# Performance work log

Hardware: AMD Instinct MI355X
Metric: run time of the kernel (lower is better)

## Reference

```python
"""Hybrid chunk-causal streaming-encoder block (1 layer) with parallel gated token mixers.

Inputs:
  x : (BATCH, SEQ, D_MODEL) float32 residual stream
  p : (DEPTH, BATCH, SEQ, 256) float32 per-layer input embeddings
  plus per-layer parameters stacked along a leading DEPTH axis and a final norm gain.
Output: (BATCH, SEQ, D_MODEL) float32.

Per layer:
  h = RMSNorm(x)
  one combined input projection h @ w_in -> [diff q | diff k | diff v | MLA c_q | MLA c_kv | MLA k_rope | gate A | gate B]
  branch A: differential attention (partial rotary on first quarter of head dims, theta 5e5)
  branch B: multi-head latent attention (low-rank q and kv, decoupled shared rotary key)
  each branch projected to D_MODEL, merged by per-channel sigmoid gates, one output projection, residual add
  SwiGLU FFN (pre-RMSNorm), residual add
  per-layer embedding: (p[i] @ w_ple) * sigmoid(RMSNorm(x) @ w_ple_gate + b), residual add
Final RMSNorm.
All attention is chunk-causal: key chunk index <= query chunk index (CHUNK = 64).
"""
import math
import jax, jax.numpy as jnp
from jax import lax
import numpy as np

D_MODEL = 1024
BATCH = 16
SEQ = 2048
DEPTH = 1

CHUNK = 64
Q_BLOCK = 128
NORM_EPS = 1e-6
NEG_INF = -1e30

DIFF_HEAD_DIM = 64
DIFF_HEADS = D_MODEL // (2 * DIFF_HEAD_DIM)
DIFF_V_DIM = 2 * DIFF_HEAD_DIM
DIFF_ROT_DIM = DIFF_HEAD_DIM // 4
ROPE_THETA = 500000.0

MLA_HEADS = 8
MLA_NOPE_DIM = 64
MLA_ROPE_DIM = 32
MLA_V_DIM = 64
MLA_Q_LORA = 3 * D_MODEL // 8
MLA_KV_LORA = D_MODEL // 4
MLA_ROPE_THETA = 10000.0

FFN_HIDDEN = ((8 * D_MODEL + 3 * 256 - 1) // (3 * 256)) * 256

PLE_DIM = 256

IN_SPLITS = (
    2 * DIFF_HEADS * DIFF_HEAD_DIM,
    2 * DIFF_HEADS * DIFF_HEAD_DIM,
    DIFF_HEADS * DIFF_V_DIM,
    MLA_Q_LORA,
    MLA_KV_LORA,
    MLA_ROPE_DIM,
    D_MODEL,
    D_MODEL,
)
IN_COLS = sum(IN_SPLITS)
IN_SPLIT_POINTS = [int(c) for c in np.cumsum(IN_SPLITS)[:-1]]


def rmsnorm(x, g):
    xf = x.astype(jnp.float32)
    y = xf * lax.rsqrt(jnp.mean(xf * xf, axis=-1, keepdims=True) + NORM_EPS)
    return (y * g.astype(jnp.float32)).astype(x.dtype)


def apply_rope(x, rot_dim, theta):
    """Rotary (rotate-half) on the first rot_dim channels of x: (B, S, H, d)."""
    seq = x.shape[1]
    half = rot_dim // 2
    pos = jnp.arange(seq, dtype=jnp.float32)
    inv_freq = theta ** (-(jnp.arange(0, rot_dim, 2, dtype=jnp.float32) / rot_dim))
    ang = pos[:, None] * inv_freq[None, :]
    cos = jnp.cos(ang)[None, :, None, :]
    sin = jnp.sin(ang)[None, :, None, :]
    xr = x[..., :rot_dim].astype(jnp.float32)
    x1, x2 = xr[..., :half], xr[..., half:]
    rot = jnp.concatenate([x1 * cos - x2 * sin, x2 * cos + x1 * sin], axis=-1).astype(x.dtype)
    return jnp.concatenate([rot, x[..., rot_dim:]], axis=-1)


def chunk_mask(q_start, seq):
    """(Q_BLOCK, seq) boolean: key chunk <= query chunk."""
    q_chunk = (q_start + jnp.arange(Q_BLOCK)) // CHUNK
    k_chunk = jnp.arange(seq) // CHUNK
    return k_chunk[None, :] <= q_chunk[:, None]


def masked_softmax(scores, mask):
    s = jnp.where(mask, scores.astype(jnp.float32), NEG_INF)
    return jax.nn.softmax(s, axis=-1)


def blocks_to_seq(o):
    """(NB, B, H, Q_BLOCK, d) -> (B, S, H, d)."""
    nb, b, h, qb, d = o.shape
    return jnp.transpose(o, (1, 0, 3, 2, 4)).reshape(b, nb * qb, h, d)


def diff_attention(q1, q2, k1, k2, v, lam):
    """q*, k*: (B, H, S, d); v: (B, H, S, 2d); lam: scalar. Returns (B, S, H, 2d)."""
    seq = q1.shape[2]
    scale = DIFF_HEAD_DIM ** -0.5

    def block(i):
        s0 = i * Q_BLOCK
        mask = chunk_mask(s0, seq)
        qb1 = lax.dynamic_slice_in_dim(q1, s0, Q_BLOCK, axis=2)
        qb2 = lax.dynamic_slice_in_dim(q2, s0, Q_BLOCK, axis=2)
        a1 = masked_softmax(jnp.einsum('bhqd,bhkd->bhqk', qb1, k1).astype(jnp.float32) * scale, mask)
        a2 = masked_softmax(jnp.einsum('bhqd,bhkd->bhqk', qb2, k2).astype(jnp.float32) * scale, mask)
        w = (a1 - lam * a2).astype(v.dtype)
        return jnp.einsum('bhqk,bhkd->bhqd', w, v)

    return blocks_to_seq(lax.map(block, jnp.arange(seq // Q_BLOCK)))


def mla_attention(q_nope, q_rope, k_nope, k_rope, v):
    """q_nope,k_nope: (B,H,S,dn); q_rope: (B,H,S,dr); k_rope: (B,S,dr) shared; v: (B,H,S,dv)."""
    seq = q_nope.shape[2]
    scale = (MLA_NOPE_DIM + MLA_ROPE_DIM) ** -0.5

    def block(i):
        s0 = i * Q_BLOCK
        mask = chunk_mask(s0, seq)
        qn = lax.dynamic_slice_in_dim(q_nope, s0, Q_BLOCK, axis=2)
        qr = lax.dynamic_slice_in_dim(q_rope, s0, Q_BLOCK, axis=2)
        s = (jnp.einsum('bhqd,bhkd->bhqk', qn, k_nope).astype(jnp.float32)
             + jnp.einsum('bhqr,bkr->bhqk', qr, k_rope).astype(jnp.float32)) * scale
        a = masked_softmax(s, mask).astype(v.dtype)
        return jnp.einsum('bhqk,bhkd->bhqd', a, v)

    return blocks_to_seq(lax.map(block, jnp.arange(seq // Q_BLOCK)))


def setup_inputs(seed: int = 0) -> dict:
    key = jax.random.key(seed)
    ks = jax.random.split(key, 32)
    f32 = jnp.float32

    def nrm(k, shape, scale):
        return jax.random.normal(k, shape, f32) * scale

    def gain(k, shape):
        return 1.0 + 0.05 * jax.random.normal(k, shape, f32)

    L, D = DEPTH, D_MODEL
    return {
        "x": nrm(ks[0], (BATCH, SEQ, D), 1.0),
        "p": nrm(ks[1], (DEPTH, BATCH, SEQ, PLE_DIM), 1.0),
        "attn_norm": gain(ks[2], (L, D)),
        "w_in": nrm(ks[3], (L, D, IN_COLS), D ** -0.5),
        "b_gate": nrm(ks[4], (L, 2, D), 0.1),
        "lam_q1": nrm(ks[5], (L, DIFF_HEAD_DIM), 0.1),
        "lam_k1": nrm(ks[6], (L, DIFF_HEAD_DIM), 0.1),
        "lam_q2": nrm(ks[7], (L, DIFF_HEAD_DIM), 0.1),
        "lam_k2": nrm(ks[8], (L, DIFF_HEAD_DIM), 0.1),
        "diff_subln": gain(ks[9], (L, DIFF_V_DIM)),
        "w_o_diff": nrm(ks[10], (L, DIFF_HEADS * DIFF_V_DIM, D), (DIFF_HEADS * DIFF_V_DIM) ** -0.5),
        "q_norm": gain(ks[11], (L, MLA_Q_LORA)),
        "w_uq": nrm(ks[12], (L, MLA_Q_LORA, MLA_HEADS * (MLA_NOPE_DIM + MLA_ROPE_DIM)), MLA_Q_LORA ** -0.5),
        "kv_norm": gain(ks[13], (L, MLA_KV_LORA)),
        "w_ukv": nrm(ks[14], (L, MLA_KV_LORA, MLA_HEADS * (MLA_NOPE_DIM + MLA_V_DIM)), MLA_KV_LORA ** -0.5),
        "w_o_mla": nrm(ks[15], (L, MLA_HEADS * MLA_V_DIM, D), (MLA_HEADS * MLA_V_DIM) ** -0.5),
        "w_out": nrm(ks[16], (L, D, D), D ** -0.5),
        "ffn_norm": gain(ks[17], (L, D)),
        "w_ffn_gate": nrm(ks[18], (L, D, FFN_HIDDEN), D ** -0.5),
        "w_ffn_up": nrm(ks[19], (L, D, FFN_HIDDEN), D ** -0.5),
        "w_ffn_down": nrm(ks[20], (L, FFN_HIDDEN, D), FFN_HIDDEN ** -0.5),
        "ple_norm": gain(ks[21], (L, D)),
        "w_ple_gate": nrm(ks[22], (L, D, D), D ** -0.5),
        "b_ple_gate": nrm(ks[23], (L, D), 0.1),
        "w_ple": nrm(ks[24], (L, PLE_DIM, D), PLE_DIM ** -0.5),
        "final_norm": gain(ks[25], (D,)),
    }


def reference(x, p, attn_norm, w_in, b_gate, lam_q1, lam_k1, lam_q2, lam_k2, diff_subln,
              w_o_diff, q_norm, w_uq, kv_norm, w_ukv, w_o_mla, w_out, ffn_norm,
              w_ffn_gate, w_ffn_up, w_ffn_down, ple_norm, w_ple_gate, b_ple_gate, w_ple,
              final_norm):
    B, S, _ = x.shape
    for i in range(DEPTH):
        h = rmsnorm(x, attn_norm[i])
        proj = jnp.einsum('bsd,dc->bsc', h, w_in[i])
        dq, dk, dv, cq, ckv, kr, ga, gb = jnp.split(proj, IN_SPLIT_POINTS, axis=-1)

        dq = apply_rope(dq.reshape(B, S, 2 * DIFF_HEADS, DIFF_HEAD_DIM), DIFF_ROT_DIM, ROPE_THETA)
        dk = apply_rope(dk.reshape(B, S, 2 * DIFF_HEADS, DIFF_HEAD_DIM), DIFF_ROT_DIM, ROPE_THETA)
        dq = jnp.transpose(dq.reshape(B, S, DIFF_HEADS, 2, DIFF_HEAD_DIM), (3, 0, 2, 1, 4))
        dk = jnp.transpose(dk.reshape(B, S, DIFF_HEADS, 2, DIFF_HEAD_DIM), (3, 0, 2, 1, 4))
        dv = jnp.transpose(dv.reshape(B, S, DIFF_HEADS, DIFF_V_DIM), (0, 2, 1, 3))
        lam_init = 0.8 - 0.6 * math.exp(-0.3 * i)
        lam = (jnp.exp(jnp.sum(lam_q1[i].astype(jnp.float32) * lam_k1[i].astype(jnp.float32)))
               - jnp.exp(jnp.sum(lam_q2[i].astype(jnp.float32) * lam_k2[i].astype(jnp.float32)))
               + lam_init)
        od = diff_attention(dq[0], dq[1], dk[0], dk[1], dv, lam)
        od = rmsnorm(od, diff_subln[i]) * (1.0 - lam_init)
        out_a = jnp.einsum('bsc,cd->bsd', od.reshape(B, S, DIFF_HEADS * DIFF_V_DIM), w_o_diff[i])

        q = jnp.einsum('bsr,rc->bsc', rmsnorm(cq, q_norm[i]), w_uq[i])
        q = q.reshape(B, S, MLA_HEADS, MLA_NOPE_DIM + MLA_ROPE_DIM)
        q_nope = jnp.transpose(q[..., :MLA_NOPE_DIM], (0, 2, 1, 3))
        q_rope = jnp.transpose(apply_rope(q[..., MLA_NOPE_DIM:], MLA_ROPE_DIM, MLA_ROPE_THETA), (0, 2, 1, 3))
        kv = jnp.einsum('bsr,rc->bsc', rmsnorm(ckv, kv_norm[i]), w_ukv[i])
        kv = kv.reshape(B, S, MLA_HEADS, MLA_NOPE_DIM + MLA_V_DIM)
        k_nope = jnp.transpose(kv[..., :MLA_NOPE_DIM], (0, 2, 1, 3))
        v_mla = jnp.transpose(kv[..., MLA_NOPE_DIM:], (0, 2, 1, 3))
        k_rope = apply_rope(kr[:, :, None, :], MLA_ROPE_DIM, MLA_ROPE_THETA)[:, :, 0, :]
        om = mla_attention(q_nope, q_rope, k_nope, k_rope, v_mla)
        out_b = jnp.einsum('bsc,cd->bsd', om.reshape(B, S, MLA_HEADS * MLA_V_DIM), w_o_mla[i])

        merged = jax.nn.sigmoid(ga + b_gate[i, 0]) * out_a + jax.nn.sigmoid(gb + b_gate[i, 1]) * out_b
        x = x + jnp.einsum('bsd,de->bse', merged, w_out[i])

        h = rmsnorm(x, ffn_norm[i])
        hid = jax.nn.silu(jnp.einsum('bsd,df->bsf', h, w_ffn_gate[i])) * jnp.einsum('bsd,df->bsf', h, w_ffn_up[i])
        x = x + jnp.einsum('bsf,fd->bsd', hid, w_ffn_down[i])

        h = rmsnorm(x, ple_norm[i])
        gate = jax.nn.sigmoid(jnp.einsum('bsd,de->bse', h, w_ple_gate[i]) + b_ple_gate[i])
        x = x + jnp.einsum('bsp,pd->bsd', p[i], w_ple[i]) * gate

    return rmsnorm(x, final_norm)
```

## Files before the change

kernel.hip:

```cpp
#include <hip/hip_runtime.h>
#include <hip/hip_cooperative_groups.h>
#include <cstdio>
#include <cstdint>
namespace cg = cooperative_groups;

constexpr int M_TOK = 32768, SEQ_LEN = 2048;
constexpr float NEPS = 1e-6f;
constexpr float LOG2E_F = 1.4426950408889634f;
constexpr float QS_D = 0.125f * LOG2E_F;
constexpr float QS_M = 0.10206207261596575f * LOG2E_F;
namespace pg8 {
#define PG8_LAS __attribute__((address_space(3)))
typedef unsigned short bf16_t;
typedef short bf16x8 __attribute__((ext_vector_type(8)));
typedef float f32x4 __attribute__((ext_vector_type(4)));
typedef unsigned u32x4 __attribute__((ext_vector_type(4)));
constexpr int BM = 256, BK = 64, HALF = 128, HTB = HALF * BK * 2  , STAGE_BYTES = 8 * HTB, NXCD = 8, WGM = 8;

__host__ __device__ __forceinline__ int lds_byte(int r, int c) { const int st = (r >> 4) * 2 + (c >> 5), rr = r & 15, cc = c & 31, ob = rr * 64 + cc * 2; return st * 1024 + (ob ^ (((ob >> 9) & 1) << 5)); }
__host__ __device__ __forceinline__ void stage_rc(int b, int& R, int& C) { const int st = b / 1024, sb = b % 1024, swz = sb ^ (((sb >> 9) & 1) << 5); R = (st >> 1) * 16 + swz / 64; C = (st & 1) * 32 + (swz % 64) / 2; }
__host__ __device__ __forceinline__ int perm32(int rho) { const int n = rho >> 4, i = rho & 15; return 8 * (i >> 2) + 4 * n + (i & 3); }

struct Unit { int pm, pn; };
struct Gemm { const bf16_t* A; const bf16_t* Bt; int M, N, K; };
// ... 21 lines not shown
__device__ __forceinline__ void ld8(const bf16_t* p, f32x4& a, f32x4& b) { const u32x4 w = *(const u32x4*)p;
    a[0] = __uint_as_float(w.x << 16); a[1] = __uint_as_float(w.x & 0xffff0000u); a[2] = __uint_as_float(w.y << 16); a[3] = __uint_as_float(w.y & 0xffff0000u);
    b[0] = __uint_as_float(w.z << 16); b[1] = __uint_as_float(w.z & 0xffff0000u); b[2] = __uint_as_float(w.w << 16); b[3] = __uint_as_float(w.w & 0xffff0000u); }
__device__ __forceinline__ void up8(const u32x4 w, f32x4& a, f32x4& b) {
    a[0] = __uint_as_float(w.x << 16); a[1] = __uint_as_float(w.x & 0xffff0000u); a[2] = __uint_as_float(w.y << 16); a[3] = __uint_as_float(w.y & 0xffff0000u);
    b[0] = __uint_as_float(w.z << 16); b[1] = __uint_as_float(w.z & 0xffff0000u); b[2] = __uint_as_float(w.w << 16); b[3] = __uint_as_float(w.w & 0xffff0000u); }
__device__ __forceinline__ float sigm(float x) { return __builtin_amdgcn_rcpf(1.f + __expf(-x)); }
__device__ __forceinline__ f32x4 sigm4(f32x4 x) { f32x4 o; o[0] = sigm(x[0]); o[1] = sigm(x[1]); o[2] = sigm(x[2]); o[3] = sigm(x[3]); return o; }
__device__ __forceinline__ float quad_sum(float s) { s += __shfl_xor(s, 16); s += __shfl_xor(s, 32); return s; }
__device__ __forceinline__ float sq4(f32x4 v) { return (v[0] * v[0] + v[1] * v[1]) + (v[2] * v[2] + v[3] * v[3]); }
__device__ __forceinline__ f32x4 rope4(f32x4 v, f32x4 t) { f32x4 o; o[0] = v[0] * t[0] - v[1] * t[1]; o[1] = v[1] * t[0] + v[0] * t[1]; o[2] = v[2] * t[2] - v[3] * t[3]; o[3] = v[3] * t[2] + v[2] * t[3]; return o; }
#define EPI_FENCE() asm volatile("" ::: "memory")
#define EPI_LOOP_AM _Pragma("unroll") for (int ai = 0; ai < 2; ++ai) _Pragma("unroll") for (int m = 0; m < 4; ++m)

struct EpiInProj {
    static constexpr bool PERM = true, AFTER_DRAIN = false;
    bf16_t *QD, *KD, *VD, *SA, *SB, *CKV, *CQ, *KR; float *SSQ, *SSKV; const float* bgate; const float* tabD; const float* tabM;
    __device__ __forceinline__ void operator()(const f32x4 (&acc)[2][2][4][2], const Unit& u, int wr, int wc, int fr, int fq) const {
        const int pn = u.pn, rbase = u.pm * BM + wr * 64 + fr, lc = wc * 32 + fq * 8;
        if (pn < 8) {
            bf16_t* dst = (pn < 4 ? QD : KD) + (pn & 3) * 256 + lc; const float sc = pn < 4 ? QS_D : 1.f;
            const bool rp = ((wc & 1) == 0) && (fq < 2);
            EPI_LOOP_AM { const int row = rbase + ai * HALF + m * 16; f32x4 t0 = {1.f, 0.f, 1.f, 0.f}, t1 = t0;
                if (rp) { const f32x4* tp = (const f32x4*)(tabD + ((size_t)(row & (SEQ_LEN - 1)) * 8 + 4 * fq) * 2); t0 = tp[0]; t1 = tp[1]; }
#pragma unroll
                for (int bj = 0; bj < 2; ++bj) st8(dst + (size_t)row * 1024 + bj * HALF, rope4(acc[ai][bj][m][0], t0) * sc, rope4(acc[ai][bj][m][1], t1) * sc);
                EPI_FENCE(); }
        } else if (pn < 12) {
            bf16_t* dst = VD + (pn - 8) * 256 + lc;
            EPI_LOOP_AM { const int row = rbase + ai * HALF + m * 16;
#pragma unroll
// ... 15 lines not shown
            EPI_LOOP_AM { const int row = rbase + ai * HALF + m * 16; float s = 0.f;
#pragma unroll
                for (int bj = 0; bj < 2; ++bj) { st8(CQ + (size_t)row * 384 + bj * HALF + lc, acc[ai][bj][m][0], acc[ai][bj][m][1]); s += sq4(acc[ai][bj][m][0]) + sq4(acc[ai][bj][m][1]); }
                s = quad_sum(s); if (fq == 0) SSQ[(size_t)row * 8 + wc] = s; }
        } else {
            EPI_LOOP_AM { const int row = rbase + ai * HALF + m * 16;
                st8(CQ + (size_t)row * 384 + 256 + lc, acc[ai][0][m][0], acc[ai][0][m][1]);
                float s = sq4(acc[ai][0][m][0]) + sq4(acc[ai][0][m][1]); s = quad_sum(s); if (fq == 0) SSQ[(size_t)row * 8 + 4 + wc] = s;
                if (wc == 0) { const f32x4* tp = (const f32x4*)(tabM + ((size_t)(row & (SEQ_LEN - 1)) * 16 + 4 * fq) * 2);
                    st8(KR + (size_t)row * 32 + fq * 8, rope4(acc[ai][1][m][0], tp[0]), rope4(acc[ai][1][m][1], tp[1])); }
                EPI_FENCE(); }
        }
    }
};
struct EpiQUp {
    static constexpr bool PERM = true, AFTER_DRAIN = false;
    const float* SSQ; const float* tabM; bf16_t* QM;
    __device__ __forceinline__ void operator()(const f32x4 (&acc)[2][2][4][2], const Unit& u, int wr, int wc, int fr, int fq) const {
        const int rbase = u.pm * BM + wr * 64 + fr, c0 = u.pn * BM + wc * 32 + fq * 8;
        const int hl0 = c0 % 96, hl1 = (c0 + HALF) % 96;
        EPI_LOOP_AM { const int row = rbase + ai * HALF + m * 16;
            const f32x4 s0 = *(const f32x4*)(SSQ + (size_t)row * 8), s1 = *(const f32x4*)(SSQ + (size_t)row * 8 + 4);
            const float rstd = __builtin_amdgcn_rsqf(((s0[0] + s0[1]) + (s0[2] + s0[3]) + (s1[0] + s1[1]) + (s1[2] + s1[3])) * (1.f / 384.f) + NEPS) * QS_M;
            const float* tb = tabM + (size_t)(row & (SEQ_LEN - 1)) * 32;
#pragma unroll
            for (int bj = 0; bj < 2; ++bj) { const int hl = bj ? hl1 : hl0; const bool rp = hl >= 64; const f32x4 id = {1.f, 0.f, 1.f, 0.f};
                const f32x4* tp = (const f32x4*)(tb + (rp ? hl - 64 : 0)); const f32x4 t0 = rp ? tp[0] : id, t1 = rp ? tp[1] : id;
                st8(QM + (size_t)row * 768 + c0 + bj * HALF, rope4(acc[ai][bj][m][0] * rstd, t0), rope4(acc[ai][bj][m][1] * rstd, t1)); EPI_FENCE(); }
            }
    }
};
struct EpiKVUp {
    static constexpr bool PERM = true, AFTER_DRAIN = false;
    const float* SSKV; bf16_t* KVM;
    __device__ __forceinline__ void operator()(const f32x4 (&acc)[2][2][4][2], const Unit& u, int wr, int wc, int fr, int fq) const {
        const int rbase = u.pm * BM + wr * 64 + fr, c0 = u.pn * BM + wc * 32 + fq * 8;
        EPI_LOOP_AM { const int row = rbase + ai * HALF + m * 16;
            const f32x4 s0 = *(const f32x4*)(SSKV + (size_t)row * 4);
            const float rstd = __builtin_amdgcn_rsqf(((s0[0] + s0[1]) + (s0[2] + s0[3])) * (1.f / 256.f) + NEPS);
#pragma unroll
            for (int bj = 0; bj < 2; ++bj) st8(KVM + (size_t)row * 1024 + c0 + bj * HALF, acc[ai][bj][m][0] * rstd, acc[ai][bj][m][1] * rstd);
            EPI_FENCE(); }
    }
};
struct EpiOutA {
    static constexpr bool PERM = true, AFTER_DRAIN = false;
    const bf16_t* SA; bf16_t* T;
    __device__ __forceinline__ void operator()(const f32x4 (&acc)[2][2][4][2], const Unit& u, int wr, int wc, int fr, int fq) const {
        const int rbase = u.pm * BM + wr * 64 + fr, c0 = u.pn * BM + wc * 32 + fq * 8;
#pragma unroll
        for (int ai = 0; ai < 2; ++ai) { u32x4 g[4][2];
#pragma unroll
            for (int m = 0; m < 4; ++m)
#pragma unroll
                for (int bj = 0; bj < 2; ++bj) g[m][bj] = __builtin_nontemporal_load((const u32x4*)(SA + (size_t)(rbase + ai * HALF + m * 16) * 1024 + c0 + bj * HALF));
            EPI_FENCE();
#pragma unroll
            for (int m = 0; m < 4; ++m)
#pragma unroll
                for (int bj = 0; bj < 2; ++bj) { f32x4 g0, g1; up8(g[m][bj], g0, g1); st8(T + (size_t)(rbase + ai * HALF + m * 16) * 1024 + c0 + bj * HALF, acc[ai][bj][m][0] * g0, acc[ai][bj][m][1] * g1); }
            EPI_FENCE(); }
    }
};
struct EpiOutB {
    static constexpr bool PERM = true, AFTER_DRAIN = false;
    const bf16_t* SB; const bf16_t* T; bf16_t* MG;
    __device__ __forceinline__ void operator()(const f32x4 (&acc)[2][2][4][2], const Unit& u, int wr, int wc, int fr, int fq) const {
        const int rbase = u.pm * BM + wr * 64 + fr, c0 = u.pn * BM + wc * 32 + fq * 8;
#pragma unroll
        for (int ai = 0; ai < 2; ++ai) { u32x4 g[4][2], t[4][2];
#pragma unroll
            for (int m = 0; m < 4; ++m)
#pragma unroll
                for (int bj = 0; bj < 2; ++bj) { const size_t o = (size_t)(rbase + ai * HALF + m * 16) * 1024 + c0 + bj * HALF; g[m][bj] = __builtin_nontemporal_load((const u32x4*)(SB + o)); t[m][bj] = *(const u32x4*)(T + o); }
            EPI_FENCE();
#pragma unroll
            for (int m = 0; m < 4; ++m)
#pragma unroll
                for (int bj = 0; bj < 2; ++bj) { f32x4 g0, g1, t0, t1; up8(g[m][bj], g0, g1); up8(t[m][bj], t0, t1);
                    st8(MG + (size_t)(rbase + ai * HALF + m * 16) * 1024 + c0 + bj * HALF, t0 + acc[ai][bj][m][0] * g0, t1 + acc[ai][bj][m][1] * g1); }
            EPI_FENCE(); }
    }
};
template <bool RES_BF16> struct EpiResid {
    static constexpr bool PERM = true, AFTER_DRAIN = false;
    const void* res; bf16_t* xb; float* SS;
    __device__ __forceinline__ void operator()(const f32x4 (&acc)[2][2][4][2], const Unit& u, int wr, int wc, int fr, int fq) const {
        const int rbase = u.pm * BM + wr * 64 + fr, c0 = u.pn * BM + wc * 32 + fq * 8;
        if constexpr (RES_BF16) {
#pragma unroll
            for (int ai = 0; ai < 2; ++ai) { u32x4 r[4][2];
#pragma unroll
                for (int m = 0; m < 4; ++m)
#pragma unroll
                    for (int bj = 0; bj < 2; ++bj) r[m][bj] = *(const u32x4*)((const bf16_t*)res + (size_t)(rbase + ai * HALF + m * 16) * 1024 + c0 + bj * HALF);
                EPI_FENCE();
#pragma unroll
                for (int m = 0; m < 4; ++m) { const int row = rbase + ai * HALF + m * 16; float s = 0.f;
#pragma unroll
                    for (int bj = 0; bj < 2; ++bj) { f32x4 r0, r1; up8(r[m][bj], r0, r1); const f32x4 v0 = r0 + acc[ai][bj][m][0], v1 = r1 + acc[ai][bj][m][1];
// ... 11 lines not shown
                        for (int bj = 0; bj < 2; ++bj) { const float* p = (const float*)res + (size_t)(rbase + ai * HALF + (2 * mp + mm) * 16) * 1024 + c0 + bj * HALF; r[mm][bj][0] = __builtin_nontemporal_load((const f32x4*)p); r[mm][bj][1] = __builtin_nontemporal_load((const f32x4*)(p + 4)); }
                    EPI_FENCE();
#pragma unroll
                    for (int mm = 0; mm < 2; ++mm) { const int m = 2 * mp + mm, row = rbase + ai * HALF + m * 16; float s = 0.f;
#pragma unroll
                        for (int bj = 0; bj < 2; ++bj) { const f32x4 v0 = r[mm][bj][0] + acc[ai][bj][m][0], v1 = r[mm][bj][1] + acc[ai][bj][m][1];
                            st8(xb + (size_t)row * 1024 + c0 + bj * HALF, v0, v1); s += sq4(v0) + sq4(v1); }
                        s = quad_sum(s); if (fq == 0) SS[(size_t)row * 16 + u.pn * 4 + wc] = s; }
                    EPI_FENCE(); }
        }
    }
};
__device__ __forceinline__ float rstd16(const float* ss) { const f32x4 a = *(const f32x4*)ss, b = *(const f32x4*)(ss + 4), c = *(const f32x4*)(ss + 8), d = *(const f32x4*)(ss + 12);
    const f32x4 t = (a + b) + (c + d); return __builtin_amdgcn_rsqf(((t[0] + t[1]) + (t[2] + t[3])) * (1.f / 1024.f) + NEPS); }
struct EpiSwiGLU {
    static constexpr bool PERM = true, AFTER_DRAIN = false;
    const float* SS; bf16_t* HID;
    __device__ __forceinline__ void operator()(const f32x4 (&acc)[2][2][4][2], const Unit& u, int wr, int wc, int fr, int fq) const {
        const int rbase = u.pm * BM + wr * 64 + fr, c0 = u.pn * HALF + wc * 32 + fq * 8;
        EPI_LOOP_AM { const int row = rbase + ai * HALF + m * 16; const float rstd = rstd16(SS + (size_t)row * 16);
            const f32x4 g0 = acc[ai][0][m][0] * rstd, g1 = acc[ai][0][m][1] * rstd, u0 = acc[ai][1][m][0] * rstd, u1 = acc[ai][1][m][1] * rstd;
            st8(HID + (size_t)row * 2816 + c0, g0 * sigm4(g0) * u0, g1 * sigm4(g1) * u1);
            EPI_FENCE(); }
    }
};
struct EpiPleA {
    static constexpr bool PERM = true, AFTER_DRAIN = false;
    bf16_t* T;
    __device__ __forceinline__ void operator()(const f32x4 (&acc)[2][2][4][2], const Unit& u, int wr, int wc, int fr, int fq) const {
        const int rbase = u.pm * BM + wr * 64 + fr, c0 = u.pn * BM + wc * 32 + fq * 8;
        EPI_LOOP_AM { const int row = rbase + ai * HALF + m * 16;
#pragma unroll
            for (int bj = 0; bj < 2; ++bj) st8(T + (size_t)row * 1024 + c0 + bj * HALF, acc[ai][bj][m][0], acc[ai][bj][m][1]); }
    }
};
struct EpiPleB {
    static constexpr bool PERM = true, AFTER_DRAIN = false;
    const float* SS2; const float* bias; const bf16_t* X2; const bf16_t* T2; bf16_t* X3; float* SS3;
    __device__ __forceinline__ void operator()(const f32x4 (&acc)[2][2][4][2], const Unit& u, int wr, int wc, int fr, int fq) const {
        const int rbase = u.pm * BM + wr * 64 + fr, c0 = u.pn * BM + wc * 32 + fq * 8;
#pragma unroll
        for (int ai = 0; ai < 2; ++ai)
#pragma unroll
          for (int mp = 0; mp < 2; ++mp) { u32x4 x[2][2], t[2][2]; float rs[2];
#pragma unroll
            for (int mm = 0; mm < 2; ++mm) { const int row = rbase + ai * HALF + (2 * mp + mm) * 16;
#pragma unroll
                for (int bj = 0; bj < 2; ++bj) { const size_t o = (size_t)row * 1024 + c0 + bj * HALF; x[mm][bj] = *(const u32x4*)(X2 + o); t[mm][bj] = *(const u32x4*)(T2 + o); }
                rs[mm] = rstd16(SS2 + (size_t)row * 16); }
            EPI_FENCE();
#pragma unroll
            for (int mm = 0; mm < 2; ++mm) { const int m = 2 * mp + mm, row = rbase + ai * HALF + m * 16; float s = 0.f;
// ... 50 lines not shown
        if (wr == 1) PG8_BAR;
        PG8_WAIT_V(2); PG8_BAR;
        PG8_STAGE(PG8_SB(1, 0), cB + kstep, voffB); PG8_STAGE(PG8_SA(1, 0), cA + kstep, voffA); PG8_STAGE(PG8_SB(1, 1), cB + hstep + kstep, voffB);
        PG8_WAIT_V(6); PG8_BAR;
    } else {
        PG8_STAGE(PG8_SB(0, 0), cB, voffB); PG8_STAGE(PG8_SA(0, 0), cA, voffA); PG8_STAGE(PG8_SB(0, 1), cB + hstep, voffB); PG8_STAGE(PG8_SA(0, 1), cA + hstep, voffA);
        if (wr == 1) PG8_BAR;
        PG8_WAIT_V(4); PG8_BAR;
        PG8_STAGE(PG8_SB(1, 0), cB + kstep, voffB); PG8_STAGE(PG8_SA(1, 0), cA + kstep, voffA); PG8_STAGE(PG8_SB(1, 1), cB + hstep + kstep, voffB);
        PG8_WAIT_V(6); PG8_BAR;
    }
    for (;;) {
        const bool has_next = S.next(ui + 1, nxt);
        const char* nA = has_next ? (const char*)g.A + (size_t)nxt.pm * tstep : cA; const char* nB = has_next ? (const char*)g.Bt + (size_t)nxt.pn * tstep : cB;
        for (int t = 0; t < nt; t += 2) {
            const bool last = (t == nt - 2);
            const char* a1 = cA + (size_t)(t + 1) * kstep;
            const char* a2 = last ? nA : cA + (size_t)(t + 2) * kstep; const char* b2 = last ? nB : cB + (size_t)(t + 2) * kstep;
            const char* a3 = a2 + kstep; const char* b3 = b2 + kstep;
            if (last && has_next) S.a_ready(nxt);
            if constexpr (SP2) {
            PG8_LDB(B0, 0, 0); PG8_LDB(B1, 0, 1); PG8_SCHED; PG8_LDA(At, 0, 0); PG8_STAGE(PG8_SA(1, 1), a1 + hstep, voffA);
            PG8_WAIT_V(8); PG8_WAIT_L(0); PG8_BAR; PG8_MMA(0, 0, At, B0); PG8_MMA(0, 1, At, B1); PG8_BAR; PG8_SCHED;
            PG8_LDA(At, 0, 1); PG8_STAGE(PG8_SB(0, 0), b2, voffB); PG8_STAGE(PG8_SB(0, 1), b2 + hstep, voffB); PG8_STAGE(PG8_SA(0, 0), a2, voffA);
            PG8_WAIT_V(8); PG8_WAIT_L(0); PG8_BAR; PG8_MMA(1, 0, At, B0); PG8_MMA(1, 1, At, B1); PG8_BAR; PG8_SCHED;
            PG8_LDB(B0, 1, 0); PG8_LDB(B1, 1, 1); PG8_SCHED; PG8_LDA(At, 1, 0); PG8_STAGE(PG8_SA(0, 1), a2 + hstep, voffA);
            PG8_WAIT_V(8); PG8_WAIT_L(0); PG8_BAR; PG8_MMA(0, 0, At, B0); PG8_MMA(0, 1, At, B1); PG8_BAR; PG8_SCHED;
            PG8_LDA(At, 1, 1); PG8_STAGE(PG8_SB(1, 0), b3, voffB); PG8_STAGE(PG8_SB(1, 1), b3 + hstep, voffB); PG8_STAGE(PG8_SA(1, 0), a3, voffA);
            PG8_WAIT_V(8); PG8_WAIT_L(0); PG8_BAR; PG8_MMA(1, 0, At, B0); PG8_MMA(1, 1, At, B1); PG8_BAR; PG8_SCHED;
            } else {
// ... 213 lines not shown
                    o2[i] = __builtin_amdgcn_mfma_f32_32x32x16_bf16(vf, __builtin_bit_cast(bf16x8, pwb[ks]), o2[i], 0, 0, 0);
                }
        }
        if (t + 1 < NT) DF_STORE(bf ^ 1);
        __syncthreads();
    }
#undef DF_LOAD
#undef DF_STORE
    const float li1 = __builtin_amdgcn_rcpf(swap_sum(l1)), c2 = lam * __builtin_amdgcn_rcpf(swap_sum(l2)); float ss = 0.f;
#pragma unroll
    for (int i = 0; i < 4; ++i)
#pragma unroll
        for (int r = 0; r < 16; ++r) { const float v = o1[i][r] * li1 - o2[i][r] * c2; o1[i][r] = v; ss += v * v; }
    ss = swap_sum(ss);
    const float rstd = __builtin_amdgcn_rsqf(ss * (1.f / 128.f) + NEPS) * 0.8f;
    bf16_t* op = OD + qrow * 1024 + h * 128 + 4 * hi;
#pragma unroll
    for (int i = 0; i < 4; ++i)
#pragma unroll
        for (int rq = 0; rq < 4; ++rq) { const int dv = 32 * i + 8 * rq; const f32x4 g = *(const f32x4*)(subln + dv + 4 * hi);
            u32x2 w; w.x = pg8::pk2(o1[i][4 * rq] * rstd * g[0], o1[i][4 * rq + 1] * rstd * g[1]); w.y = pg8::pk2(o1[i][4 * rq + 2] * rstd * g[2], o1[i][4 * rq + 3] * rstd * g[3]);
            *(u32x2*)(op + dv) = w; }
}
__device__ __forceinline__ void mla_unit(ATT_LAS char* lds, int b, int h, int qb, const bf16_t* QM, const bf16_t* KVM, const bf16_t* KR, bf16_t* OM) {
    int tid_ = threadIdx.x; asm volatile("" : "+v"(tid_)); const int tid = tid_, lane = tid & 63, wid = __builtin_amdgcn_readfirstlane(tid >> 6), r32 = lane & 31, hi = lane >> 5;
    const size_t row0 = (size_t)b * SEQ_LEN, qrow = row0 + qb * 256 + wid * 32 + r32;
    const int NT = 4 * qb + 4, myNT = 4 * qb + (wid >> 1) + 1;
    f32x16 o[2]; float li;
    attn_pass<96, 64, true>(lds, QM + qrow * 768 + h * 96 + hi * 8, KVM + row0 * 1024 + h * 128, KR + row0 * 32, KVM + row0 * 1024 + h * 128 + 64, NT, myNT, o, li);
    bf16_t* op = OM + qrow * 512 + h * 64 + 4 * hi;
#pragma unroll
    for (int i = 0; i < 2; ++i)
#pragma unroll
        for (int rq = 0; rq < 4; ++rq) { const int dv = 32 * i + 8 * rq;
            u32x2 w; w.x = pg8::pk2(o[i][4 * rq] * li, o[i][4 * rq + 1] * li); w.y = pg8::pk2(o[i][4 * rq + 2] * li, o[i][4 * rq + 3] * li);
            *(u32x2*)(op + dv) = w; }
}
}
#define LAS __attribute__((address_space(3)))
typedef unsigned short bf16;
typedef float f32x4 __attribute__((ext_vector_type(4)));
typedef unsigned v4u __attribute__((ext_vector_type(4)));
typedef unsigned v2u __attribute__((ext_vector_type(2)));
constexpr int NWAVES = 8, LDS_BYTES = 147456;
constexpr size_t MiB = 1ull << 20;
constexpr size_t WS_TABD = 0, WS_TABM = 128 * 1024, WS_LAM = 384 * 1024, WS_BAR = 512 * 1024;
constexpr size_t WS_SSQ = 1 * MiB, WS_SSKV = 2 * MiB, WS_SS1 = 3 * MiB, WS_SS2 = 5 * MiB, WS_SS3 = 7 * MiB;
constexpr size_t WS_WIN = 10 * MiB, WS_WGU = WS_WIN + 5888ull * 1024 * 2, WS_WDN = WS_WGU + 5632ull * 1024 * 2, WS_WOD = WS_WDN + 1024ull * 2816 * 2, WS_WOUT = WS_WOD + 2 * MiB,
                 WS_WPG = WS_WOUT + 2 * MiB, WS_WOM = WS_WPG + 2 * MiB, WS_WUQ = WS_WOM + 1 * MiB, WS_WUKV = WS_WUQ + 768ull * 384 * 2, WS_WPLE = WS_WUKV + 1024ull * 256 * 2, WS_WEND = WS_WPLE + 1024ull * 256 * 2;
static_assert(WS_WEND <= 47 * MiB, "weights");
constexpr size_t WS_PB = 47 * MiB;
constexpr size_t WS_XN = 64 * MiB, WS_QM = 64 * MiB, WS_X1B = 64 * MiB;
constexpr size_t WS_QD = 128 * MiB, WS_KD = 192 * MiB, WS_VD = 256 * MiB, WS_KVM = 320 * MiB;
constexpr size_t WS_T = 192 * MiB, WS_MG = 320 * MiB;
constexpr size_t WS_HID = 128 * MiB, WS_X2B = 304 * MiB;
constexpr size_t WS_X3B = 384 * MiB, WS_T2B = 448 * MiB;
constexpr size_t WS_CKV = 384 * MiB, WS_CQ = 400 * MiB, WS_KR = 424 * MiB, WS_OM = 426 * MiB;
constexpr size_t WS_END = 512 * MiB;

#define XB_TMO      128
#define XB_XCNT(j)  (256  + 64 * (j))
#define XB_XSUB(j)  (1280 + 64 * (j))
#define XB_XGEN(j)  (2304 + 64 * (j))
#define XB_TOP      3328
#define XB_TOPGEN   3392
#define XCD_BAR_WORDS 3456
#define XB_SPIN_CAP (1u << 18)

__device__ __forceinline__ unsigned xb_ld(unsigned* p)              { return __hip_atomic_load(p, __ATOMIC_RELAXED, __HIP_MEMORY_SCOPE_AGENT); }
__device__ __forceinline__ unsigned xb_add(unsigned* p, unsigned v) { return __hip_atomic_fetch_add(p, v, __ATOMIC_RELAXED, __HIP_MEMORY_SCOPE_AGENT); }
__device__ __forceinline__ unsigned xb_xcc_id() { return (unsigned)__builtin_amdgcn_s_getreg((3 << 11) | 20) & 0xFu; }
#define XB_SPIN(cond, bar) do { unsigned _sp = 0; while (cond) { __builtin_amdgcn_s_sleep(1); \
// ... 119 lines not shown
#define Wple WSP(bf16, WS_WPLE)
#define PB WSP(bf16, WS_PB)
#define XN WSP(bf16, WS_XN)
#define QM WSP(bf16, WS_QM)
#define X1B WSP(bf16, WS_X1B)
#define QD WSP(bf16, WS_QD)
#define KD WSP(bf16, WS_KD)
#define VD WSP(bf16, WS_VD)
#define KVM WSP(bf16, WS_KVM)
#define MG WSP(bf16, WS_MG)
#define HID WSP(bf16, WS_HID)
#define X2B WSP(bf16, WS_X2B)
#define CKV WSP(bf16, WS_CKV)
#define CQ WSP(bf16, WS_CQ)
#define KR WSP(bf16, WS_KR)
#define OM WSP(bf16, WS_OM)
#define TBUF WSP(bf16, WS_T)
#define X3B WSP(bf16, WS_X3B)
#define T2B WSP(bf16, WS_T2B)
#define SA ((bf16*)a.out)
#define SB ((bf16*)a.out + (size_t)M_TOK * 1024)
template <class E> __device__ __forceinline__ void run_gemm(LAS unsigned char* lds, const bf16* A, const bf16* Bt, int N, int K, const E& e) {
    asm volatile("" : "+s"(K));
    pg8::Gemm g{A, Bt, M_TOK, N, K}; pg8::StaticOrder S; S.init(M_TOK, N, (int)gridDim.x, (int)blockIdx.x);
    pg8::gemm_phase<E, pg8::StaticOrder, true, true>(lds, g, S, e);
}

__global__ void __launch_bounds__(NWAVES * 64, 2) fwd_megakernel(Args a) {
    extern __shared__ __attribute__((aligned(16))) unsigned char lds_raw[];
    cg::grid_group grid = cg::this_grid();
    LAS unsigned char* lds = (LAS unsigned char*)lds_raw;
    int tid0_ = threadIdx.x; asm volatile("" : "+v"(tid0_)); const int tid = tid0_, lane = tid & 63, wave = __builtin_amdgcn_readfirstlane(tid >> 6);
    const int G = gridDim.x, gw = blockIdx.x * NWAVES + wave, NGW = G * NWAVES;
    volatile LAS unsigned* bst = (volatile LAS unsigned*)(lds + (LDS_BYTES - 64));
    if (tid < 2) bst[tid] = 0u;
    __syncthreads();
    const XcdBarrier xbar = xcd_barrier_post((unsigned*)(a.ws + WS_BAR), bst);
#if !defined(SKIP_P0)
    {
        LAS float* scr = (LAS float*)(lds + wave * 8448);
        constexpr int I0 = 16 * 184, I1 = I0 + 16 * 176, I2 = I1 + 44 * 32, I3 = I2 + 512, I4 = I3 + 512, I5 = I4 + 512, I6 = I5 + 256, I7 = I6 + 144, I8 = I7 + 128, I9 = I8 + 128;
        for (int it = gw; it < I9; it += NGW) {
            if (it < I0)      wprep_item(1, a.w_in, nullptr, 5792, 1024, 5888, nullptr, Win, it, scr, lane);
            else if (it < I1) wprep_item(3, a.w_ffn_gate, a.w_ffn_up, 2816, 1024, 5632, a.ffn_norm, Wgu, it - I0, scr, lane);
            else if (it < I2) wprep_item(0, a.w_ffn_down, nullptr, 1024, 2816, 1024, nullptr, Wdn, it - I1, scr, lane);
            else if (it < I3) wprep_item(0, a.w_o_diff, nullptr, 1024, 1024, 1024, nullptr, Wod, it - I2, scr, lane);
            else if (it < I4) wprep_item(0, a.w_out, nullptr, 1024, 1024, 1024, nullptr, Wout, it - I3, scr, lane);
            else if (it < I5) wprep_item(0, a.w_ple_gate, nullptr, 1024, 1024, 1024, a.ple_norm, Wpg, it - I4, scr, lane);
            else if (it < I6) wprep_item(0, a.w_o_mla, nullptr, 1024, 512, 1024, nullptr, Wom, it - I5, scr, lane);
            else if (it < I7) wprep_item(2, a.w_uq, nullptr, 768, 384, 768, a.q_norm, Wuq, it - I6, scr, lane);
            else if (it < I8) wprep_item(0, a.w_ukv, nullptr, 1024, 256, 1024, a.kv_norm, Wukv, it - I7, scr, lane);
            else              wprep_item(0, a.w_ple, nullptr, 1024, 256, 1024, nullptr, Wple, it - I8, scr, lane);
        }
        for (int r0 = gw * 4; r0 < M_TOK; r0 += NGW * 4) {
            f32x4 v[4][4]; float s[4];
#pragma unroll
            for (int q = 0; q < 4; ++q) { const f32x4* xr = (const f32x4*)(a.x + (size_t)(r0 + q) * 1024) + lane; s[q] = 0.f;
#pragma unroll
                for (int j = 0; j < 4; ++j) v[q][j] = __builtin_nontemporal_load(xr + 64 * j); }
            f32x4 pq[4];
#pragma unroll
            for (int q = 0; q < 4; ++q) pq[q] = __builtin_nontemporal_load((const f32x4*)(a.p + (size_t)(r0 + q) * 256) + lane);
#pragma unroll
            for (int q = 0; q < 4; ++q) {
// ... 25 lines not shown
    xcd_barrier(xbar);
    #endif

#if !defined(SKIP_P2)
    { pg8::EpiQUp e{SSQ, tabM, QM}; run_gemm(lds, CQ, Wuq, 768, 384, e); }
    { pg8::EpiKVUp e{SSKV, KVM}; run_gemm(lds, CKV, Wukv, 1024, 256, e); }
    xcd_barrier(xbar);
    #endif

#if !defined(SKIP_P3)
    {
        const float lam = lamp[0];
        for (int i = blockIdx.x; i < 2048; i += G) {
            const int type = i >> 10, rem = i & 1023, j = rem >> 8, half = (rem >> 7) & 1, bh = rem & 127;
            const int qb = half ? (j == 0 ? 6 : j == 1 ? 4 : j == 2 ? 3 : 1) : (j == 0 ? 7 : j == 1 ? 5 : j == 2 ? 2 : 0);
            if (type == 0) att::diff_unit((ATT_LAS char*)lds, bh >> 3, bh & 7, qb, QD, KD, VD, QD, a.diff_subln, lam);
            else           att::mla_unit((ATT_LAS char*)lds, bh >> 3, bh & 7, qb, QM, KVM, KR, OM);
        }
    }
    xcd_barrier(xbar);
    #endif

#if !defined(SKIP_P4)
    { pg8::EpiOutA e{SA, TBUF}; run_gemm(lds, QD, Wod, 1024, 1024, e); }
    { pg8::EpiOutB e{SB, TBUF, MG}; run_gemm(lds, OM, Wom, 1024, 512, e); }
    xcd_barrier(xbar);
    #endif

#if !defined(SKIP_P5)
    { pg8::EpiResid<false> e{a.x, X1B, SS1}; run_gemm(lds, MG, Wout, 1024, 1024, e); }
    xcd_barrier(xbar);
    #endif

#if !defined(SKIP_P6)
    { pg8::EpiSwiGLU e{SS1, HID}; run_gemm(lds, X1B, Wgu, 5632, 1024, e); }
    xcd_barrier(xbar);
    #endif

#if !defined(SKIP_P7)
    { pg8::EpiResid<true> e{X1B, X2B, SS2}; run_gemm(lds, HID, Wdn, 1024, 2816, e); }
// ... 48 lines not shown
```

Measured before the change: 1.751 ms.

## Fuse diff and MLA output projections into one concatenated-K GEMM with mid-loop gate rescale

```diff
diff --git a/kernel.hip b/kernel.hip
--- a/kernel.hip
+++ b/kernel.hip
@@ -59,7 +59,7 @@
 #define EPI_LOOP_AM _Pragma("unroll") for (int ai = 0; ai < 2; ++ai) _Pragma("unroll") for (int m = 0; m < 4; ++m)
 
 struct EpiInProj {
-    static constexpr bool PERM = true, AFTER_DRAIN = false;
+    static constexpr bool PERM = true, AFTER_DRAIN = false, HAS_MID = false;
     bf16_t *QD, *KD, *VD, *SA, *SB, *CKV, *CQ, *KR; float *SSQ, *SSKV; const float* bgate; const float* tabD; const float* tabM;
     __device__ __forceinline__ void operator()(const f32x4 (&acc)[2][2][4][2], const Unit& u, int wr, int wc, int fr, int fq) const {
         const int pn = u.pn, rbase = u.pm * BM + wr * 64 + fr, lc = wc * 32 + fq * 8;
@@ -105,7 +105,7 @@
     }
 };
 struct EpiQUp {
-    static constexpr bool PERM = true, AFTER_DRAIN = false;
+    static constexpr bool PERM = true, AFTER_DRAIN = false, HAS_MID = false;
     const float* SSQ; const float* tabM; bf16_t* QM;
     __device__ __forceinline__ void operator()(const f32x4 (&acc)[2][2][4][2], const Unit& u, int wr, int wc, int fr, int fq) const {
         const int rbase = u.pm * BM + wr * 64 + fr, c0 = u.pn * BM + wc * 32 + fq * 8;
@@ -122,7 +122,7 @@
     }
 };
 struct EpiKVUp {
-    static constexpr bool PERM = true, AFTER_DRAIN = false;
+    static constexpr bool PERM = true, AFTER_DRAIN = false, HAS_MID = false;
     const float* SSKV; bf16_t* KVM;
     __device__ __forceinline__ void operator()(const f32x4 (&acc)[2][2][4][2], const Unit& u, int wr, int wc, int fr, int fq) const {
         const int rbase = u.pm * BM + wr * 64 + fr, c0 = u.pn * BM + wc * 32 + fq * 8;
@@ -134,9 +134,26 @@
             EPI_FENCE(); }
     }
 };
-struct EpiOutA {
-    static constexpr bool PERM = true, AFTER_DRAIN = false;
-    const bf16_t* SA; bf16_t* T;
+struct EpiMerge {
+    static constexpr bool PERM = true, AFTER_DRAIN = false, HAS_MID = true; static constexpr int MID_T = 16;
+    const bf16_t* SA; const bf16_t* SB; bf16_t* MG;
+    __device__ __forceinline__ void mid(f32x4 (&acc)[2][2][4][2], const Unit& u, int wr, int wc, int fr, int fq) const {
+        int rbase = u.pm * BM + wr * 64 + fr; const int c0 = u.pn * BM + wc * 32 + fq * 8;
+        asm volatile("" : "+v"(rbase));
+#pragma unroll
+        for (int ai = 0; ai < 2; ++ai)
+#pragma unroll
+            for (int m = 0; m < 4; ++m) { u32x4 ga[2], gb[2];
+#pragma unroll
+                for (int bj = 0; bj < 2; ++bj) { const size_t o = (size_t)(rbase + ai * HALF + m * 16) * 1024 + c0 + bj * HALF;
+                    ga[bj] = __builtin_nontemporal_load((const u32x4*)(SA + o)); gb[bj] = *(const u32x4*)(SB + o); }
+                EPI_FENCE();
+#pragma unroll
+                for (int bj = 0; bj < 2; ++bj) { f32x4 a0, a1, b0, b1; up8(ga[bj], a0, a1); up8(gb[bj], b0, b1);
+#pragma unroll
+                    for (int e = 0; e < 4; ++e) { acc[ai][bj][m][0][e] *= a0[e] * __builtin_amdgcn_rcpf(b0[e]); acc[ai][bj][m][1][e] *= a1[e] * __builtin_amdgcn_rcpf(b1[e]); } }
+                EPI_FENCE(); }
+    }
     __device__ __forceinline__ void operator()(const f32x4 (&acc)[2][2][4][2], const Unit& u, int wr, int wc, int fr, int fq) const {
         const int rbase = u.pm * BM + wr * 64 + fr, c0 = u.pn * BM + wc * 32 + fq * 8;
 #pragma unroll
@@ -144,37 +161,17 @@
 #pragma unroll
             for (int m = 0; m < 4; ++m)
 #pragma unroll
-                for (int bj = 0; bj < 2; ++bj) g[m][bj] = __builtin_nontemporal_load((const u32x4*)(SA + (size_t)(rbase + ai * HALF + m * 16) * 1024 + c0 + bj * HALF));
+                for (int bj = 0; bj < 2; ++bj) g[m][bj] = __builtin_nontemporal_load((const u32x4*)(SB + (size_t)(rbase + ai * HALF + m * 16) * 1024 + c0 + bj * HALF));
             EPI_FENCE();
 #pragma unroll
             for (int m = 0; m < 4; ++m)
 #pragma unroll
-                for (int bj = 0; bj < 2; ++bj) { f32x4 g0, g1; up8(g[m][bj], g0, g1); st8(T + (size_t)(rbase + ai * HALF + m * 16) * 1024 + c0 + bj * HALF, acc[ai][bj][m][0] * g0, acc[ai][bj][m][1] * g1); }
+                for (int bj = 0; bj < 2; ++bj) { f32x4 g0, g1; up8(g[m][bj], g0, g1); st8(MG + (size_t)(rbase + ai * HALF + m * 16) * 1024 + c0 + bj * HALF, acc[ai][bj][m][0] * g0, acc[ai][bj][m][1] * g1); }
             EPI_FENCE(); }
     }
 };
-struct EpiOutB {
-    static constexpr bool PERM = true, AFTER_DRAIN = false;
-    const bf16_t* SB; const bf16_t* T; bf16_t* MG;
-    __device__ __forceinline__ void operator()(const f32x4 (&acc)[2][2][4][2], const Unit& u, int wr, int wc, int fr, int fq) const {
-        const int rbase = u.pm * BM + wr * 64 + fr, c0 = u.pn * BM + wc * 32 + fq * 8;
-#pragma unroll
-        for (int ai = 0; ai < 2; ++ai) { u32x4 g[4][2], t[4][2];
-#pragma unroll
-            for (int m = 0; m < 4; ++m)
-#pragma unroll
-                for (int bj = 0; bj < 2; ++bj) { const size_t o = (size_t)(rbase + ai * HALF + m * 16) * 1024 + c0 + bj * HALF; g[m][bj] = __builtin_nontemporal_load((const u32x4*)(SB + o)); t[m][bj] = *(const u32x4*)(T + o); }
-            EPI_FENCE();
-#pragma unroll
-            for (int m = 0; m < 4; ++m)
-#pragma unroll
-                for (int bj = 0; bj < 2; ++bj) { f32x4 g0, g1, t0, t1; up8(g[m][bj], g0, g1); up8(t[m][bj], t0, t1);
-                    st8(MG + (size_t)(rbase + ai * HALF + m * 16) * 1024 + c0 + bj * HALF, t0 + acc[ai][bj][m][0] * g0, t1 + acc[ai][bj][m][1] * g1); }
-            EPI_FENCE(); }
-    }
-};
 template <bool RES_BF16> struct EpiResid {
-    static constexpr bool PERM = true, AFTER_DRAIN = false;
+    static constexpr bool PERM = true, AFTER_DRAIN = false, HAS_MID = false;
     const void* res; bf16_t* xb; float* SS;
     __device__ __forceinline__ void operator()(const f32x4 (&acc)[2][2][4][2], const Unit& u, int wr, int wc, int fr, int fq) const {
         const int rbase = u.pm * BM + wr * 64 + fr, c0 = u.pn * BM + wc * 32 + fq * 8;
@@ -216,7 +213,7 @@
 __device__ __forceinline__ float rstd16(const float* ss) { const f32x4 a = *(const f32x4*)ss, b = *(const f32x4*)(ss + 4), c = *(const f32x4*)(ss + 8), d = *(const f32x4*)(ss + 12);
     const f32x4 t = (a + b) + (c + d); return __builtin_amdgcn_rsqf(((t[0] + t[1]) + (t[2] + t[3])) * (1.f / 1024.f) + NEPS); }
 struct EpiSwiGLU {
-    static constexpr bool PERM = true, AFTER_DRAIN = false;
+    static constexpr bool PERM = true, AFTER_DRAIN = false, HAS_MID = false;
     const float* SS; bf16_t* HID;
     __device__ __forceinline__ void operator()(const f32x4 (&acc)[2][2][4][2], const Unit& u, int wr, int wc, int fr, int fq) const {
         const int rbase = u.pm * BM + wr * 64 + fr, c0 = u.pn * HALF + wc * 32 + fq * 8;
@@ -227,7 +224,7 @@
     }
 };
 struct EpiPleA {
-    static constexpr bool PERM = true, AFTER_DRAIN = false;
+    static constexpr bool PERM = true, AFTER_DRAIN = false, HAS_MID = false;
     bf16_t* T;
     __device__ __forceinline__ void operator()(const f32x4 (&acc)[2][2][4][2], const Unit& u, int wr, int wc, int fr, int fq) const {
         const int rbase = u.pm * BM + wr * 64 + fr, c0 = u.pn * BM + wc * 32 + fq * 8;
@@ -237,7 +234,7 @@
     }
 };
 struct EpiPleB {
-    static constexpr bool PERM = true, AFTER_DRAIN = false;
+    static constexpr bool PERM = true, AFTER_DRAIN = false, HAS_MID = false;
     const float* SS2; const float* bias; const bf16_t* X2; const bf16_t* T2; bf16_t* X3; float* SS3;
     __device__ __forceinline__ void operator()(const f32x4 (&acc)[2][2][4][2], const Unit& u, int wr, int wc, int fr, int fq) const {
         const int rbase = u.pm * BM + wr * 64 + fr, c0 = u.pn * BM + wc * 32 + fq * 8;
@@ -318,6 +315,7 @@
         const bool has_next = S.next(ui + 1, nxt);
         const char* nA = has_next ? (const char*)g.A + (size_t)nxt.pm * tstep : cA; const char* nB = has_next ? (const char*)g.Bt + (size_t)nxt.pn * tstep : cB;
         for (int t = 0; t < nt; t += 2) {
+            if constexpr (Epi::HAS_MID) { if (t == Epi::MID_T) { __builtin_amdgcn_sched_barrier(0); E.mid(acc, cur, wr, wc, fr, fq); __builtin_amdgcn_sched_barrier(0); } }
             const bool last = (t == nt - 2);
             const char* a1 = cA + (size_t)(t + 1) * kstep;
             const char* a2 = last ? nA : cA + (size_t)(t + 2) * kstep; const char* b2 = last ? nB : cB + (size_t)(t + 2) * kstep;
@@ -561,7 +559,7 @@
         for (int r = 0; r < 16; ++r) { const float v = o1[i][r] * li1 - o2[i][r] * c2; o1[i][r] = v; ss += v * v; }
     ss = swap_sum(ss);
     const float rstd = __builtin_amdgcn_rsqf(ss * (1.f / 128.f) + NEPS) * 0.8f;
-    bf16_t* op = OD + qrow * 1024 + h * 128 + 4 * hi;
+    bf16_t* op = OD + qrow * 1536 + h * 128 + 4 * hi;
 #pragma unroll
     for (int i = 0; i < 4; ++i)
 #pragma unroll
@@ -575,7 +573,7 @@
     const int NT = 4 * qb + 4, myNT = 4 * qb + (wid >> 1) + 1;
     f32x16 o[2]; float li;
     attn_pass<96, 64, true>(lds, QM + qrow * 768 + h * 96 + hi * 8, KVM + row0 * 1024 + h * 128, KR + row0 * 32, KVM + row0 * 1024 + h * 128 + 64, NT, myNT, o, li);
-    bf16_t* op = OM + qrow * 512 + h * 64 + 4 * hi;
+    bf16_t* op = OM + qrow * 1536 + 1024 + h * 64 + 4 * hi;
 #pragma unroll
     for (int i = 0; i < 2; ++i)
 #pragma unroll
@@ -602,7 +600,7 @@
 constexpr size_t WS_T = 192 * MiB, WS_MG = 320 * MiB;
 constexpr size_t WS_HID = 128 * MiB, WS_X2B = 304 * MiB;
 constexpr size_t WS_X3B = 384 * MiB, WS_T2B = 448 * MiB;
-constexpr size_t WS_CKV = 384 * MiB, WS_CQ = 400 * MiB, WS_KR = 424 * MiB, WS_OM = 426 * MiB;
+constexpr size_t WS_CKV = 384 * MiB, WS_CQ = 400 * MiB, WS_ODM = 384 * MiB, WS_KR = 480 * MiB, WS_WCAT = 482 * MiB;
 constexpr size_t WS_END = 512 * MiB;
 
 #define XB_TMO      128
@@ -752,7 +750,8 @@
 #define CKV WSP(bf16, WS_CKV)
 #define CQ WSP(bf16, WS_CQ)
 #define KR WSP(bf16, WS_KR)
-#define OM WSP(bf16, WS_OM)
+#define ODM WSP(bf16, WS_ODM)
+#define Wcat WSP(bf16, WS_WCAT)
 #define TBUF WSP(bf16, WS_T)
 #define X3B WSP(bf16, WS_X3B)
 #define T2B WSP(bf16, WS_T2B)
@@ -782,10 +781,10 @@
             if (it < I0)      wprep_item(1, a.w_in, nullptr, 5792, 1024, 5888, nullptr, Win, it, scr, lane);
             else if (it < I1) wprep_item(3, a.w_ffn_gate, a.w_ffn_up, 2816, 1024, 5632, a.ffn_norm, Wgu, it - I0, scr, lane);
             else if (it < I2) wprep_item(0, a.w_ffn_down, nullptr, 1024, 2816, 1024, nullptr, Wdn, it - I1, scr, lane);
-            else if (it < I3) wprep_item(0, a.w_o_diff, nullptr, 1024, 1024, 1024, nullptr, Wod, it - I2, scr, lane);
+            else if (it < I3) wprep_item(0, a.w_o_diff, nullptr, 1024, 1536, 1024, nullptr, Wcat, it - I2, scr, lane);
             else if (it < I4) wprep_item(0, a.w_out, nullptr, 1024, 1024, 1024, nullptr, Wout, it - I3, scr, lane);
             else if (it < I5) wprep_item(0, a.w_ple_gate, nullptr, 1024, 1024, 1024, a.ple_norm, Wpg, it - I4, scr, lane);
-            else if (it < I6) wprep_item(0, a.w_o_mla, nullptr, 1024, 512, 1024, nullptr, Wom, it - I5, scr, lane);
+            else if (it < I6) wprep_item(0, a.w_o_mla, nullptr, 1024, 1536, 1024, nullptr, Wcat + 1024, it - I5, scr, lane);
             else if (it < I7) wprep_item(2, a.w_uq, nullptr, 768, 384, 768, a.q_norm, Wuq, it - I6, scr, lane);
             else if (it < I8) wprep_item(0, a.w_ukv, nullptr, 1024, 256, 1024, a.kv_norm, Wukv, it - I7, scr, lane);
             else              wprep_item(0, a.w_ple, nullptr, 1024, 256, 1024, nullptr, Wple, it - I8, scr, lane);
@@ -841,16 +840,15 @@
         for (int i = blockIdx.x; i < 2048; i += G) {
             const int type = i >> 10, rem = i & 1023, j = rem >> 8, half = (rem >> 7) & 1, bh = rem & 127;
             const int qb = half ? (j == 0 ? 6 : j == 1 ? 4 : j == 2 ? 3 : 1) : (j == 0 ? 7 : j == 1 ? 5 : j == 2 ? 2 : 0);
-            if (type == 0) att::diff_unit((ATT_LAS char*)lds, bh >> 3, bh & 7, qb, QD, KD, VD, QD, a.diff_subln, lam);
-            else           att::mla_unit((ATT_LAS char*)lds, bh >> 3, bh & 7, qb, QM, KVM, KR, OM);
+            if (type == 0) att::diff_unit((ATT_LAS char*)lds, bh >> 3, bh & 7, qb, QD, KD, VD, ODM, a.diff_subln, lam);
+            else           att::mla_unit((ATT_LAS char*)lds, bh >> 3, bh & 7, qb, QM, KVM, KR, ODM);
         }
     }
     xcd_barrier(xbar);
     #endif
 
 #if !defined(SKIP_P4)
-    { pg8::EpiOutA e{SA, TBUF}; run_gemm(lds, QD, Wod, 1024, 1024, e); }
-    { pg8::EpiOutB e{SB, TBUF, MG}; run_gemm(lds, OM, Wom, 1024, 512, e); }
+    { pg8::EpiMerge e{SA, SB, MG}; run_gemm(lds, ODM, Wcat, 1024, 1536, e); }
     xcd_barrier(xbar);
     #endif
 
```

Result: no change. 1.742 ms (-0.5%).
